# Kernel optimization log

Measured on AMD Instinct MI355X. Metric: run time of the kernel, lower is better.

## Reference

```python
"""Hybrid bidirectional encoder trunk (2 layers) applied to two request groups with shared weights.

Per layer (sandwich RMSNorm around every sub-layer, post-norm output added to the residual):
  1. half-step SwiGLU FFN (macaron, residual weight 1/2)
  2. parallel token mixers on one normalised input, from ONE combined input projection:
     A) Conformer convolution module (GLU -> centred depthwise conv w=31 -> LayerNorm -> swish -> pointwise)
     B) bidirectional multi-scale retention (chunkwise recurrent, forward + backward scans with separate decays)
     branches merged by per-channel sigmoid gates computed from the input, then one output projection
  3. cross-attention (4 heads) into 256 memory tokens
  4. half-step SwiGLU FFN (macaron, residual weight 1/2)

Inputs:  x_prompt (BATCH, SEQ, D_MODEL), x_sample (DEC_BATCH, DEC_SEQ, D_MODEL),
         mem_prompt (BATCH, 256, D_MODEL), mem_sample (DEC_BATCH, 256, D_MODEL), weights stacked over DEPTH.
Outputs: (y_prompt (BATCH, SEQ, D_MODEL), y_sample (DEC_BATCH, DEC_SEQ, D_MODEL)).
"""
import jax, jax.numpy as jnp
from jax import lax

D_MODEL = 1024
BATCH = 8
SEQ = 4096
DEPTH = 2
DEC_BATCH = 1
DEC_SEQ = 16384

N_MEM = 256
D_FF = 2816
CONV_DIM = 512
CONV_WIDTH = 31
RET_HEADS = 8
RET_HEAD_DIM = 64
RET_DIM = RET_HEADS * RET_HEAD_DIM
RET_CHUNK = 128
XATTN_HEADS = 4
XATTN_HEAD_DIM = D_MODEL // XATTN_HEADS
ROPE_BASE = 10000.0
NORM_EPS = 1e-6
N_NORMS = 8
IN_COLS = 2 * CONV_DIM + 4 * RET_DIM + 2 * D_MODEL


def rmsnorm(x, g):
    xf = x.astype(jnp.float32)
    y = xf * lax.rsqrt(jnp.mean(xf * xf, axis=-1, keepdims=True) + NORM_EPS)
    return (y * g.astype(jnp.float32)).astype(x.dtype)


def swiglu_ffn(h, w_gu, w_down):
    gate, up = jnp.split(h @ w_gu, 2, axis=-1)
    return (jax.nn.silu(gate) * up) @ w_down


def rotary(x):
    s, dh = x.shape[1], x.shape[-1]
    half = dh // 2
    inv_freq = ROPE_BASE ** (-jnp.arange(half, dtype=jnp.float32) / half)
    ang = jnp.arange(s, dtype=jnp.float32)[:, None] * inv_freq[None, :]
    cos = jnp.cos(ang)[None, :, None, :]
    sin = jnp.sin(ang)[None, :, None, :]
    xf = x.astype(jnp.float32)
    x1, x2 = xf[..., :half], xf[..., half:]
    return jnp.concatenate([x1 * cos - x2 * sin, x1 * sin + x2 * cos], axis=-1)


def retention_direction(q, k, v, decay_param, include_diag):
    b, s, h, dh = q.shape
    c = RET_CHUNK
    n = s // c
    qc = q.reshape(b, n, c, h, dh)
    kc = k.reshape(b, n, c, h, dh)
    vc = v.reshape(b, n, c, h, dh)
    log_gamma = -jnp.exp(decay_param.astype(jnp.float32))
    pos = jnp.arange(c, dtype=jnp.float32)
    rel = pos[:, None] - pos[None, :]
    mask = (rel >= 0) if include_diag else (rel > 0)
    intra_decay = jnp.where(mask[None], jnp.exp(log_gamma[:, None, None] * jnp.where(mask, rel, 0.0)[None]), 0.0)
    scores = jnp.einsum('bnihd,bnjhd->bnhij', qc, kc) * intra_decay[None, None]
    intra = jnp.einsum('bnhij,bnjhd->bnihd', scores, vc)
    k_dec = jnp.exp(log_gamma[None, :] * (c - 1.0 - pos)[:, None])
    chunk_kv = jnp.einsum('bnjhd,bnjhe->nbhde', kc * k_dec[None, None, :, :, None], vc)
    chunk_decay = jnp.exp(log_gamma * c)[None, :, None, None]

    def step(state, kv):
        return state * chunk_decay + kv, state

    _, prev = lax.scan(step, jnp.zeros((b, h, dh, dh), jnp.float32), chunk_kv)
    q_dec = jnp.exp(log_gamma[None, :] * (pos + 1.0)[:, None])
    cross = jnp.einsum('bnihd,nbhde->bnihe', qc * q_dec[None, None, :, :, None], prev)
    return (intra + cross).reshape(b, s, h, dh)


def retention_branch(q, k, v, g, decay_fwd, decay_bwd, gn_g, w_out):
    b, s, _ = q.shape
    shp = (b, s, RET_HEADS, RET_HEAD_DIM)
    qr = rotary(q.reshape(shp))
    kr = rotary(k.reshape(shp)) * (RET_HEAD_DIM ** -0.5)
    vf = v.reshape(shp).astype(jnp.float32)
    fwd = retention_direction(qr, kr, vf, decay_fwd, True)
    bwd = jnp.flip(retention_direction(jnp.flip(qr, 1), jnp.flip(kr, 1), jnp.flip(vf, 1), decay_bwd, False), 1)
    y = fwd + bwd
    mu = jnp.mean(y, axis=-1, keepdims=True)
    var = jnp.mean(jnp.square(y - mu), axis=-1, keepdims=True)
    y = (y - mu) * lax.rsqrt(var + NORM_EPS) * gn_g.astype(jnp.float32).reshape(RET_HEADS, RET_HEAD_DIM)
    y = y.reshape(b, s, RET_DIM).astype(q.dtype)
    return (jax.nn.silu(g) * y) @ w_out


def conformer_conv_branch(a, dw_w, dw_b, ln_g, ln_b, w_pw):
    val, gate = jnp.split(a, 2, axis=-1)
    u = val * jax.nn.sigmoid(gate)
    pad = CONV_WIDTH // 2
    u = lax.conv_general_dilated(u, dw_w[:, None, :].astype(u.dtype), window_strides=(1,), padding=[(pad, pad)],
                                 dimension_numbers=('NWC', 'WIO', 'NWC'), feature_group_count=CONV_DIM) + dw_b
    uf = u.astype(jnp.float32)
    mu = jnp.mean(uf, axis=-1, keepdims=True)
    var = jnp.mean(jnp.square(uf - mu), axis=-1, keepdims=True)
    uf = (uf - mu) * lax.rsqrt(var + NORM_EPS) * ln_g.astype(jnp.float32) + ln_b.astype(jnp.float32)
    return jax.nn.silu(uf).astype(a.dtype) @ w_pw


def memory_cross_attention(h, mem, mem_g, w_q, w_kv, w_o):
    b, s, _ = h.shape
    m = mem.shape[1]
    q = (h @ w_q).reshape(b, s, XATTN_HEADS, XATTN_HEAD_DIM)
    kv = (rmsnorm(mem, mem_g) @ w_kv).reshape(b, m, 2, XATTN_HEADS, XATTN_HEAD_DIM)
    k, v = kv[:, :, 0], kv[:, :, 1]
    logits = jnp.einsum('bshd,bmhd->bhsm', q.astype(jnp.float32), k.astype(jnp.float32)) * (XATTN_HEAD_DIM ** -0.5)
    p = jax.nn.softmax(logits, axis=-1).astype(v.dtype)
    o = jnp.einsum('bhsm,bmhd->bshd', p, v).reshape(b, s, D_MODEL)
    return o @ w_o


def trunk(x, mem, norm_g, ffn1_w_gu, ffn1_w_down, w_in, conv_dw_w, conv_dw_b, conv_ln_g, conv_ln_b, conv_w_pw,
          ret_decay_fwd, ret_decay_bwd, ret_gn_g, ret_w_out, gate_b, w_mix_out, mem_norm_g,
          xattn_w_q, xattn_w_kv, xattn_w_o, ffn2_w_gu, ffn2_w_down):
    splits = [2 * CONV_DIM, 2 * CONV_DIM + RET_DIM, 2 * CONV_DIM + 2 * RET_DIM,
              2 * CONV_DIM + 3 * RET_DIM, 2 * CONV_DIM + 4 * RET_DIM]
    for l in range(DEPTH):
        f = swiglu_ffn(rmsnorm(x, norm_g[l, 0]), ffn1_w_gu[l], ffn1_w_down[l])
        x = x + 0.5 * rmsnorm(f, norm_g[l, 1])
        h = rmsnorm(x, norm_g[l, 2])
        proj = h @ w_in[l]
        conv_in, q, k, v, g, gate_logits = jnp.split(proj, splits, axis=-1)
        conv_out = conformer_conv_branch(conv_in, conv_dw_w[l], conv_dw_b[l], conv_ln_g[l], conv_ln_b[l], conv_w_pw[l])
        ret_out = retention_branch(q, k, v, g, ret_decay_fwd[l], ret_decay_bwd[l], ret_gn_g[l], ret_w_out[l])
        gate_conv, gate_ret = jnp.split(jax.nn.sigmoid(gate_logits + gate_b[l]), 2, axis=-1)
        mixed = (gate_conv * conv_out + gate_ret * ret_out) @ w_mix_out[l]
        x = x + rmsnorm(mixed, norm_g[l, 3])
        a = memory_cross_attention(rmsnorm(x, norm_g[l, 4]), mem, mem_norm_g[l], xattn_w_q[l], xattn_w_kv[l], xattn_w_o[l])
        x = x + rmsnorm(a, norm_g[l, 5])
        f = swiglu_ffn(rmsnorm(x, norm_g[l, 6]), ffn2_w_gu[l], ffn2_w_down[l])
        x = x + 0.5 * rmsnorm(f, norm_g[l, 7])
    return x


def setup_inputs(seed: int = 0) -> dict:
    key = jax.random.key(seed)
    ks = jax.random.split(key, 32)

    def w(k, shape, fan_in):
        return jax.random.normal(k, shape, jnp.float32) * (fan_in ** -0.5)

    def gain(k, shape):
        return 1.0 + 0.05 * jax.random.normal(k, shape, jnp.float32)

    def small(k, shape):
        return 0.02 * jax.random.normal(k, shape, jnp.float32)

    decay_base = jnp.log(-jnp.log1p(-(2.0 ** (-5.0 - jnp.arange(RET_HEADS, dtype=jnp.float32)))))
    return {
        'x_prompt': jax.random.normal(ks[0], (BATCH, SEQ, D_MODEL), jnp.float32),
        'x_sample': jax.random.normal(ks[1], (DEC_BATCH, DEC_SEQ, D_MODEL), jnp.float32),
        'mem_prompt': jax.random.normal(ks[2], (BATCH, N_MEM, D_MODEL), jnp.float32),
        'mem_sample': jax.random.normal(ks[3], (DEC_BATCH, N_MEM, D_MODEL), jnp.float32),
        'norm_g': gain(ks[4], (DEPTH, N_NORMS, D_MODEL)),
        'ffn1_w_gu': w(ks[5], (DEPTH, D_MODEL, 2 * D_FF), D_MODEL),
        'ffn1_w_down': w(ks[6], (DEPTH, D_FF, D_MODEL), D_FF),
        'w_in': w(ks[7], (DEPTH, D_MODEL, IN_COLS), D_MODEL),
        'conv_dw_w': w(ks[8], (DEPTH, CONV_WIDTH, CONV_DIM), CONV_WIDTH),
        'conv_dw_b': small(ks[9], (DEPTH, CONV_DIM)),
        'conv_ln_g': gain(ks[10], (DEPTH, CONV_DIM)),
        'conv_ln_b': small(ks[11], (DEPTH, CONV_DIM)),
        'conv_w_pw': w(ks[12], (DEPTH, CONV_DIM, D_MODEL), CONV_DIM),
        'ret_decay_fwd': decay_base[None, :] + 0.1 * jax.random.normal(ks[13], (DEPTH, RET_HEADS), jnp.float32),
        'ret_decay_bwd': decay_base[None, :] + 0.1 * jax.random.normal(ks[14], (DEPTH, RET_HEADS), jnp.float32),
        'ret_gn_g': gain(ks[15], (DEPTH, RET_DIM)),
        'ret_w_out': w(ks[16], (DEPTH, RET_DIM, D_MODEL), RET_DIM),
        'gate_b': small(ks[17], (DEPTH, 2 * D_MODEL)),
        'w_mix_out': w(ks[18], (DEPTH, D_MODEL, D_MODEL), D_MODEL),
        'mem_norm_g': gain(ks[19], (DEPTH, D_MODEL)),
        'xattn_w_q': w(ks[20], (DEPTH, D_MODEL, D_MODEL), D_MODEL),
        'xattn_w_kv': w(ks[21], (DEPTH, D_MODEL, 2 * D_MODEL), D_MODEL),
        'xattn_w_o': w(ks[22], (DEPTH, D_MODEL, D_MODEL), D_MODEL),
        'ffn2_w_gu': w(ks[23], (DEPTH, D_MODEL, 2 * D_FF), D_MODEL),
        'ffn2_w_down': w(ks[24], (DEPTH, D_FF, D_MODEL), D_FF),
    }


def reference(x_prompt, x_sample, mem_prompt, mem_sample, norm_g, ffn1_w_gu, ffn1_w_down, w_in,
              conv_dw_w, conv_dw_b, conv_ln_g, conv_ln_b, conv_w_pw, ret_decay_fwd, ret_decay_bwd,
              ret_gn_g, ret_w_out, gate_b, w_mix_out, mem_norm_g, xattn_w_q, xattn_w_kv, xattn_w_o,
              ffn2_w_gu, ffn2_w_down):
    y_prompt = trunk(x_prompt, mem_prompt, norm_g, ffn1_w_gu, ffn1_w_down, w_in, conv_dw_w, conv_dw_b,
                     conv_ln_g, conv_ln_b, conv_w_pw, ret_decay_fwd, ret_decay_bwd, ret_gn_g, ret_w_out,
                     gate_b, w_mix_out, mem_norm_g, xattn_w_q, xattn_w_kv, xattn_w_o, ffn2_w_gu, ffn2_w_down)
    y_sample = trunk(x_sample, mem_sample, norm_g, ffn1_w_gu, ffn1_w_down, w_in, conv_dw_w, conv_dw_b,
                     conv_ln_g, conv_ln_b, conv_w_pw, ret_decay_fwd, ret_decay_bwd, ret_gn_g, ret_w_out,
                     gate_b, w_mix_out, mem_norm_g, xattn_w_q, xattn_w_kv, xattn_w_o, ffn2_w_gu, ffn2_w_down)
    return (y_prompt, y_sample)
```

## Files before the change

kernel.hip:

```cpp
#include <hip/hip_runtime.h>
#include <hip/hip_bf16.h>
#include <hip/hip_cooperative_groups.h>
#include <cstdio>
#include <cmath>
namespace cg = cooperative_groups;

#ifndef PROBE
#define PROBE 0
#endif
#ifndef SINGLE_LAUNCH
#define SINGLE_LAUNCH 1
#endif

#define DEV __device__ __forceinline__
typedef unsigned short bf16_t;
typedef short bf16x8 __attribute__((ext_vector_type(8)));
typedef short bf16x4 __attribute__((ext_vector_type(4)));
typedef float f32x4 __attribute__((ext_vector_type(4)));
typedef unsigned u32x4 __attribute__((ext_vector_type(4)));
typedef unsigned u32x2 __attribute__((ext_vector_type(2)));

constexpr int TG = 16384;
constexpr int NGRP = 3;
constexpr int PC = 5120;
// ... 10 lines not shown
constexpr size_t WS_VMEMT = WS_KMEM + (size_t)2 * 2304 * 1024 * 2;
constexpr size_t WS_H = WS_VMEMT + (size_t)2 * 2304 * 1024 * 2;
constexpr size_t WS_HID = WS_H + (size_t)TG * 1024 * 2;
constexpr size_t WS_KVST = WS_HID;
constexpr size_t WS_PREV = WS_HID + 33554432;
constexpr size_t WS_MIXB = WS_HID + 50331648;
constexpr size_t WS_PROJ = WS_HID + (size_t)TG * 2816 * 2;
constexpr size_t WS_F = WS_PROJ;
constexpr size_t WS_QB = WS_PROJ + 67108864;
constexpr size_t WS_OB = WS_PROJ + 100663296;
constexpr size_t WS_CV = WS_PROJ + (size_t)TG * PC * 2;
constexpr size_t WS_RT = WS_CV + (size_t)TG * 512 * 2;
constexpr size_t WS_BAR = WS_RT + (size_t)TG * 512 * 2;
constexpr size_t WS_CNT = WS_BAR + 16384;
constexpr size_t WS_XBUF = WS_CNT + 32768;
constexpr size_t WS_END = WS_XBUF + 2 * 262144;

struct Params {
    const float* in[25];
    float* out;
    unsigned char* ws;
    float inv_freq[32];
    int ph_begin, ph_end;
};

extern __shared__ __attribute__((aligned(16))) unsigned char g_lds[];

DEV unsigned cvt_pk_bf16(float lo, float hi) { unsigned r; asm("v_cvt_pk_bf16_f32 %0, %1, %2" : "=v"(r) : "v"(lo), "v"(hi)); return r; }
DEV bf16_t f2bf(float v) { return (bf16_t)(cvt_pk_bf16(v, 0.f) & 0xffffu); }
DEV float bf2f(bf16_t v) { return __uint_as_float((unsigned)v << 16); }
DEV float bflo(unsigned v) { return __uint_as_float(v << 16); }
// ... 19 lines not shown
    int st = b / 1024, sb = b % 1024, swz = sb ^ (((sb >> 9) & 1) << 5);
    R = (st >> 1) * 16 + swz / 64; C = (st & 1) * 32 + (swz % 64) / 2;
}

#define LAS __attribute__((address_space(3)))
enum { EPI_F32 = 0, EPI_BF16 = 1, EPI_SWIGLU = 2, EPI_PROJ = 3, EPI_MIX = 4, EPI_KV = 5, EPI_RES = 6 };

struct GemmDesc {
    const bf16_t* A; const bf16_t* Bt; int M, N, K, epi;
    void* out;
    const bf16_t* A2; const bf16_t* Bt2; int K2;
    const bf16_t* proj;
    const float* gate_b;
    bf16_t* out2;
    size_t bt_layer_stride;
    float* X; const float* gpost; const float* gnext; bf16_t* Hout; float scale; float* xbuf; unsigned* cnt; unsigned expect, skip1;
};

template <int EPI> DEV void gemm_phase(const GemmDesc& g) {
    LAS unsigned char* lds = (LAS unsigned char*)g_lds;
    const int tid = TIDX, wid = __builtin_amdgcn_readfirstlane(tid >> 6), lane = tid & 63, wr = wid >> 2, wc = wid & 3, fr = lane & 15, fq = lane >> 4;
    const int K = g.K, nt = K / BK;
    const int nM = g.M / BM, nN = g.N / BM, nwg = nM * nN, G = gridDim.x, cblk = BIDX;
    const bool dual = (EPI == EPI_MIX);
    unsigned voff[2];
#pragma unroll
    for (int i = 0; i < 2; ++i) { int R, C; stage_rc(tid * 16 + i * 8192, R, C); voff[i] = (unsigned)(R * K + C) * 2u; }
    const size_t kstep = (size_t)(BK * 2), hstep = (size_t)HALF * K * 2, tstep = 2 * hstep;
    const unsigned ldsw = (unsigned)wid * 1024u;
    const int aoff = lds_byte(wr * 64 + fr, fq * 8), boff = lds_byte(wc * 32 + fr, fq * 8);
#define PG_SA(b, h) (((b) * 2 + (h)) * (HT * 2))
// ... 113 lines not shown
            for (int ai = 0; ai < 2; ++ai)
#pragma unroll
                for (int m = 0; m < 4; ++m) {
                    float* o = (float*)g.out + (size_t)(r0 + ai * 128 + m * 16) * g.N + c0;
#pragma unroll
                    for (int bj = 0; bj < 2; ++bj)
#pragma unroll
                        for (int n = 0; n < 2; ++n) *(f32x4*)(o + bj * 128 + n * 4) = acc[ai][bj][m][n];
                }
        } else if (EPI == EPI_BF16 || EPI == EPI_PROJ) {
            const bool sg = (EPI == EPI_PROJ) && (bcol >= C_GC);
#pragma unroll
            for (int ai = 0; ai < 2; ++ai)
#pragma unroll
                for (int m = 0; m < 4; ++m) {
                    bf16_t* o = (bf16_t*)g.out + (size_t)(r0 + ai * 128 + m * 16) * g.N + c0;
#pragma unroll
                    for (int bj = 0; bj < 2; ++bj) {
                        f32x4 v0 = acc[ai][bj][m][0], v1 = acc[ai][bj][m][1];
                        if (sg) {
                            const f32x4 b0 = *(const f32x4*)(g.gate_b + (c0 - C_GC) + bj * 128), b1 = *(const f32x4*)(g.gate_b + (c0 - C_GC) + bj * 128 + 4);
#pragma unroll
                            for (int j = 0; j < 4; ++j) { v0[j] = sigmoidf_(v0[j] + b0[j]); v1[j] = sigmoidf_(v1[j] + b1[j]); }
                        }
                        u32x4 w; w[0] = cvt_pk_bf16(v0[0], v0[1]); w[1] = cvt_pk_bf16(v0[2], v0[3]); w[2] = cvt_pk_bf16(v1[0], v1[1]); w[3] = cvt_pk_bf16(v1[2], v1[3]);
                        *(u32x4*)(o + bj * 128) = w;
                    }
                }
        } else if (EPI == EPI_SWIGLU) {
            const int hc0 = (bcol >> 1) + wc * 32 + fq * 8;
#pragma unroll
            for (int ai = 0; ai < 2; ++ai)
#pragma unroll
                for (int m = 0; m < 4; ++m) {
                    bf16_t* o = (bf16_t*)g.out + (size_t)(r0 + ai * 128 + m * 16) * (g.N >> 1) + hc0;
                    const f32x4 g0 = acc[ai][0][m][0], g1 = acc[ai][0][m][1], u0 = acc[ai][1][m][0], u1 = acc[ai][1][m][1];
                    u32x4 w; w[0] = cvt_pk_bf16(siluf_(g0[0]) * u0[0], siluf_(g0[1]) * u0[1]); w[1] = cvt_pk_bf16(siluf_(g0[2]) * u0[2], siluf_(g0[3]) * u0[3]);
                    w[2] = cvt_pk_bf16(siluf_(g1[0]) * u1[0], siluf_(g1[1]) * u1[1]); w[3] = cvt_pk_bf16(siluf_(g1[2]) * u1[2], siluf_(g1[3]) * u1[3]);
                    *(u32x4*)o = w;
                }
        } else {
#pragma unroll
            for (int ai = 0; ai < 2; ++ai)
#pragma unroll
                for (int m = 0; m < 4; ++m) {
// ... 23 lines not shown
#pragma unroll
                    for (int m = 0; m < 4; ++m)
#pragma unroll
                        for (int n = 0; n < 2; ++n) acc[a][b][m][n] = (f32x4){0.f, 0.f, 0.f, 0.f};
        }
        pm = npm; pn = npn; seg = nseg; cA = nA; cB = nB; ++ui;
    }
    PG_WAIT_V(0);
    if (wr == 0) PG_BAR;
    PG_BAR;
    if (EPI == EPI_RES) {
        LAS float* P = (LAS float*)lds;
        LAS float* Sr = (LAS float*)(lds + 4096);
        const int brow = pm * BM, bcol = pn * BM;
        const int r0 = brow + wr * 64 + fr, c0 = bcol + wc * 32 + fq * 8, lr0 = wr * 64 + fr;
#pragma unroll 1
        for (int e = 0; e < 2; ++e) {
            if (e == 1 && g.gnext == nullptr) break;
#pragma unroll
            for (int ai = 0; ai < 2; ++ai)
#pragma unroll
                for (int m = 0; m < 4; ++m) {
                    float q = 0.f;
#pragma unroll
                    for (int bj = 0; bj < 2; ++bj)
#pragma unroll
                        for (int n = 0; n < 2; ++n) { const f32x4 v = acc[ai][bj][m][n]; q += (v[0] * v[0] + v[1] * v[1]) + (v[2] * v[2] + v[3] * v[3]); }
                    q += __shfl_xor(q, 16); q += __shfl_xor(q, 32);
                    if (fq == 0) P[(ai * 128 + lr0 + m * 16) * 4 + wc] = q;
                }
            __syncthreads();
            float* xb = g.xbuf + (size_t)e * 65536 + (size_t)pm * 1024;
            unsigned* cn = g.cnt + (size_t)e * 4096 + (size_t)pm * 64;
            if (tid < 256) {
                const float tot = (P[tid * 4] + P[tid * 4 + 1]) + (P[tid * 4 + 2] + P[tid * 4 + 3]);
                __hip_atomic_store((unsigned*)xb + tid * 4 + pn, __float_as_uint(tot), __ATOMIC_RELAXED, __HIP_MEMORY_SCOPE_AGENT);
            }
            asm volatile("s_waitcnt vmcnt(0)" ::: "memory");
            __syncthreads();
            if (tid == 0) {
                (void)__hip_atomic_fetch_add(cn, 1u, __ATOMIC_RELAXED, __HIP_MEMORY_SCOPE_AGENT);
                unsigned sp = 0;
                const unsigned want = g.expect - (unsigned)e * g.skip1;
                while (__hip_atomic_load(cn, __ATOMIC_RELAXED, __HIP_MEMORY_SCOPE_AGENT) < want) { __builtin_amdgcn_s_sleep(1); if (++sp > (1u << 22)) break; }
            }
            __syncthreads();
            if (tid < 256) {
                unsigned* xu = (unsigned*)xb + tid * 4;
                const float t0 = __uint_as_float(__hip_atomic_load(xu + 0, __ATOMIC_RELAXED, __HIP_MEMORY_SCOPE_AGENT)), t1 = __uint_as_float(__hip_atomic_load(xu + 1, __ATOMIC_RELAXED, __HIP_MEMORY_SCOPE_AGENT));
                const float t2 = __uint_as_float(__hip_atomic_load(xu + 2, __ATOMIC_RELAXED, __HIP_MEMORY_SCOPE_AGENT)), t3 = __uint_as_float(__hip_atomic_load(xu + 3, __ATOMIC_RELAXED, __HIP_MEMORY_SCOPE_AGENT));
                Sr[tid] = 1.0f / sqrtf(((t0 + t1) + (t2 + t3)) * (1.f / 1024.f) + 1e-6f);
            }
            __syncthreads();
            if (e == 0) {
#pragma unroll
                for (int ai = 0; ai < 2; ++ai)
#pragma unroll
                    for (int m = 0; m < 4; ++m) {
                        const float r = Sr[ai * 128 + lr0 + m * 16] * g.scale;
                        float* xr = g.X + (size_t)(r0 + ai * 128 + m * 16) * 1024 + c0;
#pragma unroll
                        for (int bj = 0; bj < 2; ++bj)
#pragma unroll
                            for (int n = 0; n < 2; ++n) {
                                const f32x4 x = *(const f32x4*)(xr + bj * 128 + n * 4);
                                const f32x4 gp = *(const f32x4*)(g.gpost + c0 + bj * 128 + n * 4);
                                const f32x4 v = x + acc[ai][bj][m][n] * r * gp;
                                acc[ai][bj][m][n] = v;
                                *(f32x4*)(xr + bj * 128 + n * 4) = v;
                            }
                    }
            } else {
#pragma unroll
                for (int ai = 0; ai < 2; ++ai)
#pragma unroll
                    for (int m = 0; m < 4; ++m) {
                        const float r = Sr[ai * 128 + lr0 + m * 16];
                        bf16_t* hr = g.Hout + (size_t)(r0 + ai * 128 + m * 16) * 1024 + c0;
#pragma unroll
                        for (int bj = 0; bj < 2; ++bj) {
                            const f32x4 gn0 = *(const f32x4*)(g.gnext + c0 + bj * 128), gn1 = *(const f32x4*)(g.gnext + c0 + bj * 128 + 4);
                            const f32x4 v0 = acc[ai][bj][m][0] * r * gn0, v1 = acc[ai][bj][m][1] * r * gn1;
                            u32x4 w; w[0] = cvt_pk_bf16(v0[0], v0[1]); w[1] = cvt_pk_bf16(v0[2], v0[3]); w[2] = cvt_pk_bf16(v1[0], v1[1]); w[3] = cvt_pk_bf16(v1[2], v1[3]);
                            *(u32x4*)(hr + bj * 128) = w;
                        }
                    }
            }
        }
    }
#undef PG_SA
#undef PG_SB
#undef PG_STAGE
#undef PG_LDA
#undef PG_LDB
#undef PG_MMA
#undef PG_NEXT
#undef PG_ABASE
#undef PG_BBASE
}

DEV void transpose_mat(const float* __restrict__ src, const int K, const int N, bf16_t* __restrict__ dst, const int perm, const float scale) {
    float* tile = (float*)g_lds;
    const int nkt = K / 64, ntile = nkt * (N / 64), tid = TIDX, bid = BIDX;
    for (int t = bid; t < ntile; t += gridDim.x) {
        const int rt = t / nkt, kt = t - rt * nkt, rho0 = rt * 64;
        const int cbase = perm ? (((rho0 & 255) >> 7) * 2816 + (rho0 >> 8) * 128 + (rho0 & 127)) : rho0;
        __syncthreads();
#pragma unroll
        for (int i = 0; i < 8; ++i) { const int kk = (tid >> 6) + 8 * i, cc = tid & 63; tile[kk * 65 + cc] = src[(size_t)(kt * 64 + kk) * N + cbase + cc]; }
        __syncthreads();
#pragma unroll
        for (int i = 0; i < 4; ++i) {
            const int rr = (tid >> 5) + 16 * i, k2 = (tid & 31) * 2;
            const int r32 = rr & 31, cc = (rr & 32) + 8 * ((r32 & 15) >> 2) + 4 * (r32 >> 4) + (r32 & 3);
            *(unsigned*)(dst + (size_t)(rho0 + rr) * K + kt * 64 + k2) = cvt_pk_bf16(tile[k2 * 65 + cc] * scale, tile[(k2 + 1) * 65 + cc] * scale);
        }
    }
}

DEV void setup_phase(const Params& p) {
    bf16_t* wt = (bf16_t*)(p.ws + WS_WT);
    for (int l = 0; l < 2; ++l) {
        bf16_t* w = wt + (size_t)l * WL;
        transpose_mat(p.in[5] + (size_t)l * 1024 * 5632, 1024, 5632, w + O_GU1, 1, 1.f);
        transpose_mat(p.in[6] + (size_t)l * 2816 * 1024, 2816, 1024, w + O_D1, 0, 1.f);
        transpose_mat(p.in[7] + (size_t)l * 1024 * 5120, 1024, 5120, w + O_IN, 0, 1.f);
        transpose_mat(p.in[12] + (size_t)l * 512 * 1024, 512, 1024, w + O_PW, 0, 1.f);
        transpose_mat(p.in[16] + (size_t)l * 512 * 1024, 512, 1024, w + O_RO, 0, 1.f);
        transpose_mat(p.in[18] + (size_t)l * 1024 * 1024, 1024, 1024, w + O_MIX, 0, 1.f);
        transpose_mat(p.in[20] + (size_t)l * 1024 * 1024, 1024, 1024, w + O_Q, 0, 0.0625f);
        transpose_mat(p.in[21] + (size_t)l * 1024 * 2048, 1024, 2048, w + O_KV, 0, 1.f);
        transpose_mat(p.in[22] + (size_t)l * 1024 * 1024, 1024, 1024, w + O_O, 0, 1.f);
        transpose_mat(p.in[23] + (size_t)l * 1024 * 5632, 1024, 5632, w + O_GU2, 1, 1.f);
        transpose_mat(p.in[24] + (size_t)l * 2816 * 1024, 2816, 1024, w + O_D2, 0, 1.f);
    }
    float2* rot = (float2*)(p.ws + WS_ROT);
    const int tid0 = TIDX, bid0 = BIDX;
    for (int idx = bid0 * NTHREADS + tid0; idx < 16384 * 32; idx += gridDim.x * NTHREADS) {
        const int pos = idx >> 5, i = idx & 31;
        const float ang = (float)pos * p.inv_freq[i];
        double rev = (double)ang * 0.15915494309189535;
        rev -= floor(rev);
        const float fr = (float)rev;
        rot[idx] = make_float2(__builtin_amdgcn_cosf(fr), __builtin_amdgcn_sinf(fr));
    }
    bf16_t* memn = (bf16_t*)(p.ws + WS_MEMN);
    const int lane = tid0 & 63, gw = bid0 * 8 + (tid0 >> 6), nw = gridDim.x * 8;
    for (int rr = gw; rr < 2 * 2304; rr += nw) {
        const int l = rr / 2304, row = rr - l * 2304;
// ... 1 lines not shown
        const float* mg = p.in[19] + l * 1024;
        f32x4 x[4]; float ss = 0.f;
#pragma unroll
        for (int i = 0; i < 4; ++i) { x[i] = *(const f32x4*)(src + i * 256 + lane * 4); ss += x[i][0] * x[i][0] + x[i][1] * x[i][1] + x[i][2] * x[i][2] + x[i][3] * x[i][3]; }
        ss = wave_sum(ss);
        const float r = 1.0f / sqrtf(ss * (1.f / 1024.f) + 1e-6f);
#pragma unroll
        for (int i = 0; i < 4; ++i) {
            const f32x4 gg = *(const f32x4*)(mg + i * 256 + lane * 4);
            u32x2 w; w[0] = cvt_pk_bf16(x[i][0] * r * gg[0], x[i][1] * r * gg[1]); w[1] = cvt_pk_bf16(x[i][2] * r * gg[2], x[i][3] * r * gg[3]);
            *(u32x2*)(memn + (size_t)rr * 1024 + i * 256 + lane * 4) = w;
        }
    }
}

DEV void rowwise_phase(const float* __restrict__ Xsrc, float* __restrict__ X, const float* __restrict__ F, const float scale,
                       const float* __restrict__ gpost, const float* __restrict__ gnext, bf16_t* __restrict__ H) {
    const int tid0 = TIDX, bid0 = BIDX;
    const int lane = tid0 & 63, gw = bid0 * 8 + (tid0 >> 6), nw = gridDim.x * 8;
    for (int row = gw; row < TG; row += nw) {
        f32x4 x[4];
#pragma unroll
        for (int i = 0; i < 4; ++i) x[i] = *(const f32x4*)(Xsrc + (size_t)row * 1024 + i * 256 + lane * 4);
        if (F) {
            f32x4 f[4]; float ss = 0.f;
#pragma unroll
            for (int i = 0; i < 4; ++i) { f[i] = *(const f32x4*)(F + (size_t)row * 1024 + i * 256 + lane * 4); ss += f[i][0] * f[i][0] + f[i][1] * f[i][1] + f[i][2] * f[i][2] + f[i][3] * f[i][3]; }
            ss = wave_sum(ss);
            const float r = scale / sqrtf(ss * (1.f / 1024.f) + 1e-6f);
#pragma unroll
            for (int i = 0; i < 4; ++i) { const f32x4 gp = *(const f32x4*)(gpost + i * 256 + lane * 4); x[i] += f[i] * r * gp; }
        }
#pragma unroll
        for (int i = 0; i < 4; ++i) *(f32x4*)(X + (size_t)row * 1024 + i * 256 + lane * 4) = x[i];
        if (gnext) {
            float ss = 0.f;
#pragma unroll
            for (int i = 0; i < 4; ++i) ss += x[i][0] * x[i][0] + x[i][1] * x[i][1] + x[i][2] * x[i][2] + x[i][3] * x[i][3];
            ss = wave_sum(ss);
            const float r = 1.0f / sqrtf(ss * (1.f / 1024.f) + 1e-6f);
#pragma unroll
            for (int i = 0; i < 4; ++i) {
                const f32x4 gg = *(const f32x4*)(gnext + i * 256 + lane * 4);
                u32x2 w; w[0] = cvt_pk_bf16(x[i][0] * r * gg[0], x[i][1] * r * gg[1]); w[1] = cvt_pk_bf16(x[i][2] * r * gg[2], x[i][3] * r * gg[3]);
                *(u32x2*)(H + (size_t)row * 1024 + i * 256 + lane * 4) = w;
            }
        }
    }
}

DEV void conv_phase(const bf16_t* __restrict__ PROJ, bf16_t* __restrict__ CV, const float* __restrict__ dw_w, const float* __restrict__ dw_b,
                    const float* __restrict__ ln_g, const float* __restrict__ ln_b, const int S) {
    bf16_t* us = (bf16_t*)g_lds;
    float* red = (float*)(g_lds + 62 * 512 * 2);
    float* stat = red + 8 * 32 * 2;
    const int tid = TIDX, bid = BIDX, c = tid, wid = tid >> 6, lane = tid & 63;
    float w[31];
#pragma unroll
    for (int k = 0; k < 31; ++k) w[k] = dw_w[k * 512 + c];
    const float bias = dw_b[c], lg = ln_g[c], lb = ln_b[c];
    for (int u = bid; u < TG / 32; u += gridDim.x) {
        const int t0 = u * 32, seq = t0 / S, pos0 = t0 - seq * S;
// ... 397 lines not shown
    const float2* rot = (const float2*)(ws + WS_ROT);
    GemmDesc gd{};
    int kind = 0;
    int g = 0, l = 0, s = 0;
    if (ph == 1) {
        gd.A = (const bf16_t*)(ws + WS_MEMN); gd.Bt = (const bf16_t*)(ws + WS_WT) + O_KV; gd.M = 2 * 2304; gd.N = 2048; gd.K = 1024; gd.epi = EPI_KV;
        gd.out = ws + WS_KMEM; gd.out2 = (bf16_t*)(ws + WS_VMEMT); gd.bt_layer_stride = WL;
    } else {
        const int idx = ph - 2; g = idx / PH_PER_GROUP; const int r = idx - g * PH_PER_GROUP;
        if (r < 14) { l = 0; s = r; } else { l = 1; s = r - 13; }
    }
    const int S = (g < 2) ? 4096 : 16384;
    const bf16_t* W = (const bf16_t*)(ws + WS_WT) + (size_t)l * WL;
    const float* ng = p.in[4] + (size_t)l * 8 * 1024;
    const float* xin = (g < 2) ? p.in[0] + (size_t)g * TG * 1024 : p.in[1];
    float* X = p.out + (size_t)g * TG * 1024;
    int fk = -1;
    if (ph >= 2) {
        gd.M = TG; gd.X = X; gd.Hout = H; gd.xbuf = (float*)(ws + WS_XBUF); gd.cnt = (unsigned*)(ws + WS_CNT);
        switch (s) {
        case 0: kind = 1; break;
        case 1: gd.A = H; gd.Bt = W + O_GU1; gd.N = 5632; gd.K = 1024; gd.epi = EPI_SWIGLU; gd.out = HID; break;
        case 2: gd.A = HID; gd.Bt = W + O_D1; gd.N = 1024; gd.K = 2816; gd.epi = EPI_RES; fk = 0; gd.scale = 0.5f; gd.gpost = ng + 1 * 1024; gd.gnext = ng + 2 * 1024; break;
        case 3: gd.A = H; gd.Bt = W + O_IN; gd.N = PC; gd.K = 1024; gd.epi = EPI_PROJ; gd.out = PROJ; gd.gate_b = p.in[17] + (size_t)l * 2048; break;
        case 4: kind = 2; break;
        case 5: kind = 3; break;
        case 6: kind = 4; break;
        case 7: gd.A = CV; gd.Bt = W + O_PW; gd.N = 1024; gd.K = 512; gd.epi = EPI_MIX; gd.out = MIXB; gd.A2 = RT; gd.Bt2 = W + O_RO; gd.K2 = 512; gd.proj = PROJ; break;
        case 8: gd.A = MIXB; gd.Bt = W + O_MIX; gd.N = 1024; gd.K = 1024; gd.epi = EPI_RES; fk = 1; gd.scale = 1.f; gd.gpost = ng + 3 * 1024; gd.gnext = ng + 4 * 1024; break;
        case 9: gd.A = H; gd.Bt = W + O_Q; gd.N = 1024; gd.K = 1024; gd.epi = EPI_BF16; gd.out = QB; break;
        case 10: kind = 5; break;
        case 11: gd.A = OB; gd.Bt = W + O_O; gd.N = 1024; gd.K = 1024; gd.epi = EPI_RES; fk = 2; gd.scale = 1.f; gd.gpost = ng + 5 * 1024; gd.gnext = ng + 6 * 1024; break;
        case 12: gd.A = H; gd.Bt = W + O_GU2; gd.N = 5632; gd.K = 1024; gd.epi = EPI_SWIGLU; gd.out = HID; break;
        default: gd.A = HID; gd.Bt = W + O_D2; gd.N = 1024; gd.K = 2816; gd.epi = EPI_RES; fk = 3; gd.scale = 0.5f; gd.gpost = ng + 7 * 1024; gd.gnext = (l == 0) ? p.in[4] + (size_t)8 * 1024 : nullptr; break;
        }
        gd.expect = 4u * (unsigned)(g * 8 + l * 4 + fk + 1); gd.skip1 = 4u * (unsigned)g;
    }
    if (kind == 0) {
        switch (gd.epi) {
        case EPI_RES: gemm_phase<EPI_RES>(gd); break;
        case EPI_BF16:
#if PROBE == 12
            gemm_phase<EPI_BF16>(gd);
#endif
            gemm_phase<EPI_BF16>(gd); break;
        case EPI_SWIGLU:
#if PROBE == 6
            for (int rep = 0; rep < 2; ++rep)
#endif
            gemm_phase<EPI_SWIGLU>(gd);
#if PROBE == 10
// ... 1 lines not shown
#endif
            break;
        case EPI_PROJ:
#if PROBE == 7
            for (int rep = 0; rep < 2; ++rep)
#endif
            gemm_phase<EPI_PROJ>(gd); break;
        case EPI_MIX:
#if PROBE == 13
            gemm_phase<EPI_MIX>(gd);
#endif
            gemm_phase<EPI_MIX>(gd); break;
        default: gemm_phase<EPI_KV>(gd); break;
        }
    }
    else if (kind == 1) rowwise_phase(xin, X, nullptr, 1.f, nullptr, ng, H);
    else if (kind == 2) {
        conv_phase(PROJ, CV, p.in[8] + (size_t)l * 31 * 512, p.in[9] + l * 512, p.in[10] + l * 512, p.in[11] + l * 512, S);
        r1_phase(PROJ, rot, KVST, p.in[13] + l * 8, p.in[14] + l * 8, S);
    } else if (kind == 3) {
#if PROBE == 11
        r2_phase(KVST, PREV, p.in[13] + l * 8, p.in[14] + l * 8, S);
#endif
        r2_phase(KVST, PREV, p.in[13] + l * 8, p.in[14] + l * 8, S);
    }
    else if (kind == 4) r3_phase(PROJ, rot, PREV, RT, p.in[13] + l * 8, p.in[14] + l * 8, p.in[15] + l * 512, S);
    else attn_phase(QB, (const bf16_t*)(ws + WS_KMEM) + (size_t)l * 2304 * 1024, (const bf16_t*)(ws + WS_VMEMT) + (size_t)l * 2304 * 1024, OB, S, g);
}

__global__ void __launch_bounds__(NTHREADS) mega(const Params p) {
#if SINGLE_LAUNCH
// ... 53 lines not shown
```

Baseline: 7.500 ms.

## Fold pre-norm gains into weights and keep bf16 residual with deferred row-norm scaling

The residual stream is now stored as bf16 in the H buffer instead of fp32 X plus a separate normalised H copy. The residual epilogue drops its second cross-tile norm reduction and instead emits per-tile partial sums of squares. Consumer GEMMs (SwiGLU, projection, Q) rescale their accumulators by the row rsqrt, and the pre-norm gain vectors are folded into the transposed weights. This removes one global synchronisation round and the fp32 residual read/write per residual GEMM. The cost is that the residual is accumulated in bf16, which adds precision risk, and the final layer writes fp32 output directly.

```diff
diff --git a/kernel.hip b/kernel.hip
--- a/kernel.hip
+++ b/kernel.hip
@@ -48,7 +48,8 @@
 constexpr size_t WS_BAR = WS_RT + (size_t)TG * 512 * 2;
 constexpr size_t WS_CNT = WS_BAR + 16384;
 constexpr size_t WS_XBUF = WS_CNT + 32768;
-constexpr size_t WS_END = WS_XBUF + 2 * 262144;
+constexpr size_t WS_ROWSS = WS_XBUF + 2 * 262144;
+constexpr size_t WS_END = WS_ROWSS + (size_t)TG * 16;
 
 struct Params {
     const float* in[25];
@@ -98,7 +99,10 @@
     const float* gate_b;
     bf16_t* out2;
     size_t bt_layer_stride;
-    float* X; const float* gpost; const float* gnext; bf16_t* Hout; float scale; float* xbuf; unsigned* cnt; unsigned expect, skip1;
+    bf16_t* XB; const float* gpost; float scale; float* xbuf; unsigned* cnt; unsigned expect;
+    float* rowss_out;
+    float* outf;
+    const float* rowss;
 };
 
 template <int EPI> DEV void gemm_phase(const GemmDesc& g) {
@@ -242,6 +246,15 @@
             for (int ai = 0; ai < 2; ++ai)
 #pragma unroll
                 for (int m = 0; m < 4; ++m) {
+                    const f32x4 q = *(const f32x4*)(g.rowss + (size_t)(r0 + ai * 128 + m * 16) * 4);
+                    const float rs = 1.0f / sqrtf(((q[0] + q[1]) + (q[2] + q[3])) * (1.f / 1024.f) + 1e-6f);
+#pragma unroll
+                    for (int bj = 0; bj < 2; ++bj) { acc[ai][bj][m][0] *= rs; acc[ai][bj][m][1] *= rs; }
+                }
+#pragma unroll
+            for (int ai = 0; ai < 2; ++ai)
+#pragma unroll
+                for (int m = 0; m < 4; ++m) {
                     bf16_t* o = (bf16_t*)g.out + (size_t)(r0 + ai * 128 + m * 16) * g.N + c0;
 #pragma unroll
                     for (int bj = 0; bj < 2; ++bj) {
@@ -257,6 +270,15 @@
                 }
         } else if (EPI == EPI_SWIGLU) {
             const int hc0 = (bcol >> 1) + wc * 32 + fq * 8;
+#pragma unroll
+            for (int ai = 0; ai < 2; ++ai)
+#pragma unroll
+                for (int m = 0; m < 4; ++m) {
+                    const f32x4 q = *(const f32x4*)(g.rowss + (size_t)(r0 + ai * 128 + m * 16) * 4);
+                    const float rs = 1.0f / sqrtf(((q[0] + q[1]) + (q[2] + q[3])) * (1.f / 1024.f) + 1e-6f);
+#pragma unroll
+                    for (int bj = 0; bj < 2; ++bj) { acc[ai][bj][m][0] *= rs; acc[ai][bj][m][1] *= rs; }
+                }
 #pragma unroll
             for (int ai = 0; ai < 2; ++ai)
 #pragma unroll
@@ -310,79 +332,73 @@
         LAS float* Sr = (LAS float*)(lds + 4096);
         const int brow = pm * BM, bcol = pn * BM;
         const int r0 = brow + wr * 64 + fr, c0 = bcol + wc * 32 + fq * 8, lr0 = wr * 64 + fr;
-#pragma unroll 1
-        for (int e = 0; e < 2; ++e) {
-            if (e == 1 && g.gnext == nullptr) break;
-#pragma unroll
-            for (int ai = 0; ai < 2; ++ai)
-#pragma unroll
-                for (int m = 0; m < 4; ++m) {
-                    float q = 0.f;
-#pragma unroll
-                    for (int bj = 0; bj < 2; ++bj)
-#pragma unroll
-                        for (int n = 0; n < 2; ++n) { const f32x4 v = acc[ai][bj][m][n]; q += (v[0] * v[0] + v[1] * v[1]) + (v[2] * v[2] + v[3] * v[3]); }
-                    q += __shfl_xor(q, 16); q += __shfl_xor(q, 32);
-                    if (fq == 0) P[(ai * 128 + lr0 + m * 16) * 4 + wc] = q;
-                }
-            __syncthreads();
-            float* xb = g.xbuf + (size_t)e * 65536 + (size_t)pm * 1024;
-            unsigned* cn = g.cnt + (size_t)e * 4096 + (size_t)pm * 64;
-            if (tid < 256) {
-                const float tot = (P[tid * 4] + P[tid * 4 + 1]) + (P[tid * 4 + 2] + P[tid * 4 + 3]);
-                __hip_atomic_store((unsigned*)xb + tid * 4 + pn, __float_as_uint(tot), __ATOMIC_RELAXED, __HIP_MEMORY_SCOPE_AGENT);
-            }
-            asm volatile("s_waitcnt vmcnt(0)" ::: "memory");
-            __syncthreads();
-            if (tid == 0) {
-                (void)__hip_atomic_fetch_add(cn, 1u, __ATOMIC_RELAXED, __HIP_MEMORY_SCOPE_AGENT);
-                unsigned sp = 0;
-                const unsigned want = g.expect - (unsigned)e * g.skip1;
-                while (__hip_atomic_load(cn, __ATOMIC_RELAXED, __HIP_MEMORY_SCOPE_AGENT) < want) { __builtin_amdgcn_s_sleep(1); if (++sp > (1u << 22)) break; }
-            }
-            __syncthreads();
-            if (tid < 256) {
-                unsigned* xu = (unsigned*)xb + tid * 4;
-                const float t0 = __uint_as_float(__hip_atomic_load(xu + 0, __ATOMIC_RELAXED, __HIP_MEMORY_SCOPE_AGENT)), t1 = __uint_as_float(__hip_atomic_load(xu + 1, __ATOMIC_RELAXED, __HIP_MEMORY_SCOPE_AGENT));
-                const float t2 = __uint_as_float(__hip_atomic_load(xu + 2, __ATOMIC_RELAXED, __HIP_MEMORY_SCOPE_AGENT)), t3 = __uint_as_float(__hip_atomic_load(xu + 3, __ATOMIC_RELAXED, __HIP_MEMORY_SCOPE_AGENT));
-                Sr[tid] = 1.0f / sqrtf(((t0 + t1) + (t2 + t3)) * (1.f / 1024.f) + 1e-6f);
-            }
-            __syncthreads();
-            if (e == 0) {
-#pragma unroll
-                for (int ai = 0; ai < 2; ++ai)
-#pragma unroll
-                    for (int m = 0; m < 4; ++m) {
-                        const float r = Sr[ai * 128 + lr0 + m * 16] * g.scale;
-                        float* xr = g.X + (size_t)(r0 + ai * 128 + m * 16) * 1024 + c0;
-#pragma unroll
-                        for (int bj = 0; bj < 2; ++bj)
-#pragma unroll
-                            for (int n = 0; n < 2; ++n) {
-                                const f32x4 x = *(const f32x4*)(xr + bj * 128 + n * 4);
-                                const f32x4 gp = *(const f32x4*)(g.gpost + c0 + bj * 128 + n * 4);
-                                const f32x4 v = x + acc[ai][bj][m][n] * r * gp;
-                                acc[ai][bj][m][n] = v;
-                                *(f32x4*)(xr + bj * 128 + n * 4) = v;
-                            }
+#pragma unroll
+        for (int ai = 0; ai < 2; ++ai)
+#pragma unroll
+            for (int m = 0; m < 4; ++m) {
+                float q = 0.f;
+#pragma unroll
+                for (int bj = 0; bj < 2; ++bj)
+#pragma unroll
+                    for (int n = 0; n < 2; ++n) { const f32x4 v = acc[ai][bj][m][n]; q += (v[0] * v[0] + v[1] * v[1]) + (v[2] * v[2] + v[3] * v[3]); }
+                q += __shfl_xor(q, 16); q += __shfl_xor(q, 32);
+                if (fq == 0) P[(ai * 128 + lr0 + m * 16) * 4 + wc] = q;
+            }
+        __syncthreads();
+        unsigned* xb = (unsigned*)g.xbuf + (size_t)pm * 1024;
+        unsigned* cn = g.cnt + (size_t)pm * 64;
+        if (tid < 256) {
+            const float tot = (P[tid * 4] + P[tid * 4 + 1]) + (P[tid * 4 + 2] + P[tid * 4 + 3]);
+            __hip_atomic_store(xb + tid * 4 + pn, __float_as_uint(tot), __ATOMIC_RELAXED, __HIP_MEMORY_SCOPE_AGENT);
+        }
+        asm volatile("s_waitcnt vmcnt(0)" ::: "memory");
+        __syncthreads();
+        if (tid == 0) {
+            (void)__hip_atomic_fetch_add(cn, 1u, __ATOMIC_RELAXED, __HIP_MEMORY_SCOPE_AGENT);
+            unsigned sp = 0;
+            while (__hip_atomic_load(cn, __ATOMIC_RELAXED, __HIP_MEMORY_SCOPE_AGENT) < g.expect) { __builtin_amdgcn_s_sleep(1); if (++sp > (1u << 22)) break; }
+        }
+        __syncthreads();
+        if (tid < 256) {
+            unsigned* xu = xb + tid * 4;
+            const float t0 = __uint_as_float(__hip_atomic_load(xu + 0, __ATOMIC_RELAXED, __HIP_MEMORY_SCOPE_AGENT)), t1 = __uint_as_float(__hip_atomic_load(xu + 1, __ATOMIC_RELAXED, __HIP_MEMORY_SCOPE_AGENT));
+            const float t2 = __uint_as_float(__hip_atomic_load(xu + 2, __ATOMIC_RELAXED, __HIP_MEMORY_SCOPE_AGENT)), t3 = __uint_as_float(__hip_atomic_load(xu + 3, __ATOMIC_RELAXED, __HIP_MEMORY_SCOPE_AGENT));
+            Sr[tid] = g.scale / sqrtf(((t0 + t1) + (t2 + t3)) * (1.f / 1024.f) + 1e-6f);
+        }
+        __syncthreads();
+        f32x4 gp[2][2];
+#pragma unroll
+        for (int bj = 0; bj < 2; ++bj)
+#pragma unroll
+            for (int n = 0; n < 2; ++n) gp[bj][n] = *(const f32x4*)(g.gpost + c0 + bj * 128 + n * 4);
+        const bool fin = (g.outf != nullptr);
+#pragma unroll
+        for (int ai = 0; ai < 2; ++ai)
+#pragma unroll
+            for (int m = 0; m < 4; ++m) {
+                const float av = Sr[ai * 128 + lr0 + m * 16];
+                bf16_t* xr = g.XB + (size_t)(r0 + ai * 128 + m * 16) * 1024 + c0;
+                float q = 0.f;
+#pragma unroll
+                for (int bj = 0; bj < 2; ++bj) {
+                    const u32x4 xw = *(const u32x4*)(xr + bj * 128);
+                    f32x4 v0 = acc[ai][bj][m][0] * av * gp[bj][0], v1 = acc[ai][bj][m][1] * av * gp[bj][1];
+                    v0[0] += bflo(xw[0]); v0[1] += bfhi(xw[0]); v0[2] += bflo(xw[1]); v0[3] += bfhi(xw[1]);
+                    v1[0] += bflo(xw[2]); v1[1] += bfhi(xw[2]); v1[2] += bflo(xw[3]); v1[3] += bfhi(xw[3]);
+                    q += ((v0[0] * v0[0] + v0[1] * v0[1]) + (v0[2] * v0[2] + v0[3] * v0[3])) + ((v1[0] * v1[0] + v1[1] * v1[1]) + (v1[2] * v1[2] + v1[3] * v1[3]));
+                    if (fin) {
+                        float* orow = g.outf + (size_t)(r0 + ai * 128 + m * 16) * 1024 + c0 + bj * 128;
+                        *(f32x4*)orow = v0; *(f32x4*)(orow + 4) = v1;
+                    } else {
+                        u32x4 w; w[0] = cvt_pk_bf16(v0[0], v0[1]); w[1] = cvt_pk_bf16(v0[2], v0[3]); w[2] = cvt_pk_bf16(v1[0], v1[1]); w[3] = cvt_pk_bf16(v1[2], v1[3]);
+                        *(u32x4*)(xr + bj * 128) = w;
                     }
-            } else {
-#pragma unroll
-                for (int ai = 0; ai < 2; ++ai)
-#pragma unroll
-                    for (int m = 0; m < 4; ++m) {
-                        const float r = Sr[ai * 128 + lr0 + m * 16];
-                        bf16_t* hr = g.Hout + (size_t)(r0 + ai * 128 + m * 16) * 1024 + c0;
-#pragma unroll
-                        for (int bj = 0; bj < 2; ++bj) {
-                            const f32x4 gn0 = *(const f32x4*)(g.gnext + c0 + bj * 128), gn1 = *(const f32x4*)(g.gnext + c0 + bj * 128 + 4);
-                            const f32x4 v0 = acc[ai][bj][m][0] * r * gn0, v1 = acc[ai][bj][m][1] * r * gn1;
-                            u32x4 w; w[0] = cvt_pk_bf16(v0[0], v0[1]); w[1] = cvt_pk_bf16(v0[2], v0[3]); w[2] = cvt_pk_bf16(v1[0], v1[1]); w[3] = cvt_pk_bf16(v1[2], v1[3]);
-                            *(u32x4*)(hr + bj * 128) = w;
-                        }
-                    }
-            }
-        }
+                }
+                q += __shfl_xor(q, 16); q += __shfl_xor(q, 32);
+                if (fq == 0) P[(ai * 128 + lr0 + m * 16) * 4 + wc] = q;
+            }
+        __syncthreads();
+        if (tid < 256) g.rowss_out[(size_t)(brow + tid) * 4 + pn] = (P[tid * 4] + P[tid * 4 + 1]) + (P[tid * 4 + 2] + P[tid * 4 + 3]);
     }
 #undef PG_SA
 #undef PG_SB
@@ -395,7 +411,7 @@
 #undef PG_BBASE
 }
 
-DEV void transpose_mat(const float* __restrict__ src, const int K, const int N, bf16_t* __restrict__ dst, const int perm, const float scale) {
+DEV void transpose_mat(const float* __restrict__ src, const int K, const int N, bf16_t* __restrict__ dst, const int perm, const float scale, const float* __restrict__ kscale) {
     float* tile = (float*)g_lds;
     const int nkt = K / 64, ntile = nkt * (N / 64), tid = TIDX, bid = BIDX;
     for (int t = bid; t < ntile; t += gridDim.x) {
@@ -403,7 +419,7 @@
         const int cbase = perm ? (((rho0 & 255) >> 7) * 2816 + (rho0 >> 8) * 128 + (rho0 & 127)) : rho0;
         __syncthreads();
 #pragma unroll
-        for (int i = 0; i < 8; ++i) { const int kk = (tid >> 6) + 8 * i, cc = tid & 63; tile[kk * 65 + cc] = src[(size_t)(kt * 64 + kk) * N + cbase + cc]; }
+        for (int i = 0; i < 8; ++i) { const int kk = (tid >> 6) + 8 * i, cc = tid & 63; tile[kk * 65 + cc] = src[(size_t)(kt * 64 + kk) * N + cbase + cc] * (kscale ? kscale[kt * 64 + kk] : 1.0f); }
         __syncthreads();
 #pragma unroll
         for (int i = 0; i < 4; ++i) {
@@ -418,17 +434,18 @@
     bf16_t* wt = (bf16_t*)(p.ws + WS_WT);
     for (int l = 0; l < 2; ++l) {
         bf16_t* w = wt + (size_t)l * WL;
-        transpose_mat(p.in[5] + (size_t)l * 1024 * 5632, 1024, 5632, w + O_GU1, 1, 1.f);
-        transpose_mat(p.in[6] + (size_t)l * 2816 * 1024, 2816, 1024, w + O_D1, 0, 1.f);
-        transpose_mat(p.in[7] + (size_t)l * 1024 * 5120, 1024, 5120, w + O_IN, 0, 1.f);
-        transpose_mat(p.in[12] + (size_t)l * 512 * 1024, 512, 1024, w + O_PW, 0, 1.f);
-        transpose_mat(p.in[16] + (size_t)l * 512 * 1024, 512, 1024, w + O_RO, 0, 1.f);
-        transpose_mat(p.in[18] + (size_t)l * 1024 * 1024, 1024, 1024, w + O_MIX, 0, 1.f);
-        transpose_mat(p.in[20] + (size_t)l * 1024 * 1024, 1024, 1024, w + O_Q, 0, 0.0625f);
-        transpose_mat(p.in[21] + (size_t)l * 1024 * 2048, 1024, 2048, w + O_KV, 0, 1.f);
-        transpose_mat(p.in[22] + (size_t)l * 1024 * 1024, 1024, 1024, w + O_O, 0, 1.f);
-        transpose_mat(p.in[23] + (size_t)l * 1024 * 5632, 1024, 5632, w + O_GU2, 1, 1.f);
-        transpose_mat(p.in[24] + (size_t)l * 2816 * 1024, 2816, 1024, w + O_D2, 0, 1.f);
+        const float* ngl = p.in[4] + (size_t)l * 8 * 1024;
+        transpose_mat(p.in[5] + (size_t)l * 1024 * 5632, 1024, 5632, w + O_GU1, 1, 1.f, ngl + 0 * 1024);
+        transpose_mat(p.in[6] + (size_t)l * 2816 * 1024, 2816, 1024, w + O_D1, 0, 1.f, nullptr);
+        transpose_mat(p.in[7] + (size_t)l * 1024 * 5120, 1024, 5120, w + O_IN, 0, 1.f, ngl + 2 * 1024);
+        transpose_mat(p.in[12] + (size_t)l * 512 * 1024, 512, 1024, w + O_PW, 0, 1.f, nullptr);
+        transpose_mat(p.in[16] + (size_t)l * 512 * 1024, 512, 1024, w + O_RO, 0, 1.f, nullptr);
+        transpose_mat(p.in[18] + (size_t)l * 1024 * 1024, 1024, 1024, w + O_MIX, 0, 1.f, nullptr);
+        transpose_mat(p.in[20] + (size_t)l * 1024 * 1024, 1024, 1024, w + O_Q, 0, 0.0625f, ngl + 4 * 1024);
+        transpose_mat(p.in[21] + (size_t)l * 1024 * 2048, 1024, 2048, w + O_KV, 0, 1.f, nullptr);
+        transpose_mat(p.in[22] + (size_t)l * 1024 * 1024, 1024, 1024, w + O_O, 0, 1.f, nullptr);
+        transpose_mat(p.in[23] + (size_t)l * 1024 * 5632, 1024, 5632, w + O_GU2, 1, 1.f, ngl + 6 * 1024);
+        transpose_mat(p.in[24] + (size_t)l * 2816 * 1024, 2816, 1024, w + O_D2, 0, 1.f, nullptr);
     }
     float2* rot = (float2*)(p.ws + WS_ROT);
     const int tid0 = TIDX, bid0 = BIDX;
@@ -460,38 +477,20 @@
     }
 }
 
-DEV void rowwise_phase(const float* __restrict__ Xsrc, float* __restrict__ X, const float* __restrict__ F, const float scale,
-                       const float* __restrict__ gpost, const float* __restrict__ gnext, bf16_t* __restrict__ H) {
+DEV void rw0_phase(const float* __restrict__ Xsrc, bf16_t* __restrict__ XB, float* __restrict__ rowss) {
     const int tid0 = TIDX, bid0 = BIDX;
     const int lane = tid0 & 63, gw = bid0 * 8 + (tid0 >> 6), nw = gridDim.x * 8;
     for (int row = gw; row < TG; row += nw) {
-        f32x4 x[4];
-#pragma unroll
-        for (int i = 0; i < 4; ++i) x[i] = *(const f32x4*)(Xsrc + (size_t)row * 1024 + i * 256 + lane * 4);
-        if (F) {
-            f32x4 f[4]; float ss = 0.f;
-#pragma unroll
-            for (int i = 0; i < 4; ++i) { f[i] = *(const f32x4*)(F + (size_t)row * 1024 + i * 256 + lane * 4); ss += f[i][0] * f[i][0] + f[i][1] * f[i][1] + f[i][2] * f[i][2] + f[i][3] * f[i][3]; }
-            ss = wave_sum(ss);
-            const float r = scale / sqrtf(ss * (1.f / 1024.f) + 1e-6f);
-#pragma unroll
-            for (int i = 0; i < 4; ++i) { const f32x4 gp = *(const f32x4*)(gpost + i * 256 + lane * 4); x[i] += f[i] * r * gp; }
-        }
-#pragma unroll
-        for (int i = 0; i < 4; ++i) *(f32x4*)(X + (size_t)row * 1024 + i * 256 + lane * 4) = x[i];
-        if (gnext) {
-            float ss = 0.f;
-#pragma unroll
-            for (int i = 0; i < 4; ++i) ss += x[i][0] * x[i][0] + x[i][1] * x[i][1] + x[i][2] * x[i][2] + x[i][3] * x[i][3];
-            ss = wave_sum(ss);
-            const float r = 1.0f / sqrtf(ss * (1.f / 1024.f) + 1e-6f);
-#pragma unroll
-            for (int i = 0; i < 4; ++i) {
-                const f32x4 gg = *(const f32x4*)(gnext + i * 256 + lane * 4);
-                u32x2 w; w[0] = cvt_pk_bf16(x[i][0] * r * gg[0], x[i][1] * r * gg[1]); w[1] = cvt_pk_bf16(x[i][2] * r * gg[2], x[i][3] * r * gg[3]);
-                *(u32x2*)(H + (size_t)row * 1024 + i * 256 + lane * 4) = w;
-            }
-        }
+        f32x4 x[4]; float ss = 0.f;
+#pragma unroll
+        for (int i = 0; i < 4; ++i) { x[i] = *(const f32x4*)(Xsrc + (size_t)row * 1024 + i * 256 + lane * 4); ss += x[i][0] * x[i][0] + x[i][1] * x[i][1] + x[i][2] * x[i][2] + x[i][3] * x[i][3]; }
+        ss = wave_sum(ss);
+#pragma unroll
+        for (int i = 0; i < 4; ++i) {
+            u32x2 w; w[0] = cvt_pk_bf16(x[i][0], x[i][1]); w[1] = cvt_pk_bf16(x[i][2], x[i][3]);
+            *(u32x2*)(XB + (size_t)row * 1024 + i * 256 + lane * 4) = w;
+        }
+        if (lane == 0) *(f32x4*)(rowss + (size_t)row * 4) = (f32x4){ss, 0.f, 0.f, 0.f};
     }
 }
 
@@ -919,27 +918,28 @@
     const bf16_t* W = (const bf16_t*)(ws + WS_WT) + (size_t)l * WL;
     const float* ng = p.in[4] + (size_t)l * 8 * 1024;
     const float* xin = (g < 2) ? p.in[0] + (size_t)g * TG * 1024 : p.in[1];
-    float* X = p.out + (size_t)g * TG * 1024;
+    float* OUT = p.out + (size_t)g * TG * 1024;
+    float* rowss = (float*)(ws + WS_ROWSS);
     int fk = -1;
     if (ph >= 2) {
-        gd.M = TG; gd.X = X; gd.Hout = H; gd.xbuf = (float*)(ws + WS_XBUF); gd.cnt = (unsigned*)(ws + WS_CNT);
+        gd.M = TG; gd.XB = H; gd.xbuf = (float*)(ws + WS_XBUF); gd.cnt = (unsigned*)(ws + WS_CNT); gd.rowss = rowss; gd.rowss_out = rowss;
         switch (s) {
         case 0: kind = 1; break;
         case 1: gd.A = H; gd.Bt = W + O_GU1; gd.N = 5632; gd.K = 1024; gd.epi = EPI_SWIGLU; gd.out = HID; break;
-        case 2: gd.A = HID; gd.Bt = W + O_D1; gd.N = 1024; gd.K = 2816; gd.epi = EPI_RES; fk = 0; gd.scale = 0.5f; gd.gpost = ng + 1 * 1024; gd.gnext = ng + 2 * 1024; break;
+        case 2: gd.A = HID; gd.Bt = W + O_D1; gd.N = 1024; gd.K = 2816; gd.epi = EPI_RES; fk = 0; gd.scale = 0.5f; gd.gpost = ng + 1 * 1024; break;
         case 3: gd.A = H; gd.Bt = W + O_IN; gd.N = PC; gd.K = 1024; gd.epi = EPI_PROJ; gd.out = PROJ; gd.gate_b = p.in[17] + (size_t)l * 2048; break;
         case 4: kind = 2; break;
         case 5: kind = 3; break;
         case 6: kind = 4; break;
         case 7: gd.A = CV; gd.Bt = W + O_PW; gd.N = 1024; gd.K = 512; gd.epi = EPI_MIX; gd.out = MIXB; gd.A2 = RT; gd.Bt2 = W + O_RO; gd.K2 = 512; gd.proj = PROJ; break;
-        case 8: gd.A = MIXB; gd.Bt = W + O_MIX; gd.N = 1024; gd.K = 1024; gd.epi = EPI_RES; fk = 1; gd.scale = 1.f; gd.gpost = ng + 3 * 1024; gd.gnext = ng + 4 * 1024; break;
+        case 8: gd.A = MIXB; gd.Bt = W + O_MIX; gd.N = 1024; gd.K = 1024; gd.epi = EPI_RES; fk = 1; gd.scale = 1.f; gd.gpost = ng + 3 * 1024; break;
         case 9: gd.A = H; gd.Bt = W + O_Q; gd.N = 1024; gd.K = 1024; gd.epi = EPI_BF16; gd.out = QB; break;
         case 10: kind = 5; break;
-        case 11: gd.A = OB; gd.Bt = W + O_O; gd.N = 1024; gd.K = 1024; gd.epi = EPI_RES; fk = 2; gd.scale = 1.f; gd.gpost = ng + 5 * 1024; gd.gnext = ng + 6 * 1024; break;
+        case 11: gd.A = OB; gd.Bt = W + O_O; gd.N = 1024; gd.K = 1024; gd.epi = EPI_RES; fk = 2; gd.scale = 1.f; gd.gpost = ng + 5 * 1024; break;
         case 12: gd.A = H; gd.Bt = W + O_GU2; gd.N = 5632; gd.K = 1024; gd.epi = EPI_SWIGLU; gd.out = HID; break;
-        default: gd.A = HID; gd.Bt = W + O_D2; gd.N = 1024; gd.K = 2816; gd.epi = EPI_RES; fk = 3; gd.scale = 0.5f; gd.gpost = ng + 7 * 1024; gd.gnext = (l == 0) ? p.in[4] + (size_t)8 * 1024 : nullptr; break;
-        }
-        gd.expect = 4u * (unsigned)(g * 8 + l * 4 + fk + 1); gd.skip1 = 4u * (unsigned)g;
+        default: gd.A = HID; gd.Bt = W + O_D2; gd.N = 1024; gd.K = 2816; gd.epi = EPI_RES; fk = 3; gd.scale = 0.5f; gd.gpost = ng + 7 * 1024; gd.outf = (l == 1) ? OUT : nullptr; break;
+        }
+        gd.expect = 4u * (unsigned)(g * 8 + l * 4 + fk + 1);
     }
     if (kind == 0) {
         switch (gd.epi) {
@@ -971,7 +971,7 @@
         default: gemm_phase<EPI_KV>(gd); break;
         }
     }
-    else if (kind == 1) rowwise_phase(xin, X, nullptr, 1.f, nullptr, ng, H);
+    else if (kind == 1) rw0_phase(xin, H, rowss);
     else if (kind == 2) {
         conv_phase(PROJ, CV, p.in[8] + (size_t)l * 31 * 512, p.in[9] + l * 512, p.in[10] + l * 512, p.in[11] + l * 512, S);
         r1_phase(PROJ, rot, KVST, p.in[13] + l * 8, p.in[14] + l * 8, S);
```

Result: no change. 7.431 ms (-0.9%).
